# Performance work log

Hardware: AMD Instinct MI355X
Metric: run time of the kernel (lower is better)

The kernel has to match this reference:

```python
import jax, jax.numpy as jnp
from jax import lax

D_MODEL = 1024
BATCH = 8
SEQ = 4096
DEPTH = 2
DEC_BATCH = 16
DEC_SEQ = 2048

D_FF = 2816
BLOCK = 128
SGU_WIDTH = 512
SGU_GROUPS = 4
SGU_GROUP_DIM = SGU_WIDTH // SGU_GROUPS
HEAD_DIM = 64
ATT_HEADS = 8
ATT_KV_HEADS = 2
ATT_REP = ATT_HEADS // ATT_KV_HEADS
WINDOW = 128
ROPE_THETA = 500000.0
ROPE_DIM = HEAD_DIM // 4
AB_IN = 2 * SGU_WIDTH + (ATT_HEADS + 2 * ATT_KV_HEADS) * HEAD_DIM
AB_OUT = SGU_WIDTH + ATT_HEADS * HEAD_DIM
NA_HEADS = 16
NA_WIDTH = NA_HEADS * HEAD_DIM
NA_KH = 8
NA_KW = 16
GRID_W = 64
EPS = 1e-6
NEG_INF = -1e30


def rmsnorm(x, g):
    x32 = x.astype(jnp.float32)
    y = x32 * lax.rsqrt(jnp.mean(x32 * x32, axis=-1, keepdims=True) + EPS)
    return y.astype(x.dtype) * g


def layer_norm(x, g, b):
    x32 = x.astype(jnp.float32)
    mu = jnp.mean(x32, axis=-1, keepdims=True)
    var = jnp.mean(jnp.square(x32 - mu), axis=-1, keepdims=True)
    y = (x32 - mu) * lax.rsqrt(var + EPS)
    return y.astype(x.dtype) * g + b


def swiglu(h, wg, wu, wd):
    return (jax.nn.silu(h @ wg) * (h @ wu)) @ wd


def rope_partial(x):
    L = x.shape[1]
    inv = jnp.power(ROPE_THETA, -jnp.arange(0, ROPE_DIM, 2, dtype=jnp.float32) / ROPE_DIM)
    ang = jnp.arange(L, dtype=jnp.float32)[:, None] * inv[None, :]
    cos = jnp.cos(ang)[None, :, None, :]
    sin = jnp.sin(ang)[None, :, None, :]
    xr = x[..., :ROPE_DIM].astype(jnp.float32)
    x1, x2 = xr[..., :ROPE_DIM // 2], xr[..., ROPE_DIM // 2:]
    rot = jnp.concatenate([x1 * cos - x2 * sin, x2 * cos + x1 * sin], axis=-1).astype(x.dtype)
    return jnp.concatenate([rot, x[..., ROPE_DIM:]], axis=-1)


def window_gqa(q, k, v, sink):
    B, L = q.shape[0], q.shape[1]
    nb = L // BLOCK
    qb = q.reshape(B, nb, BLOCK, ATT_KV_HEADS, ATT_REP, HEAD_DIM)
    pad = ((0, 0), (BLOCK, BLOCK), (0, 0), (0, 0))
    kp = jnp.pad(k, pad).reshape(B, nb + 2, BLOCK, ATT_KV_HEADS, HEAD_DIM)
    vp = jnp.pad(v, pad).reshape(B, nb + 2, BLOCK, ATT_KV_HEADS, HEAD_DIM)
    kw = jnp.concatenate([kp[:, :-2], kp[:, 1:-1], kp[:, 2:]], axis=2)
    vw = jnp.concatenate([vp[:, :-2], vp[:, 1:-1], vp[:, 2:]], axis=2)
    s = jnp.einsum('bnqgrd,bnkgd->bngrqk', qb, kw).astype(jnp.float32) * (HEAD_DIM ** -0.5)
    qpos = jnp.arange(nb)[:, None] * BLOCK + jnp.arange(BLOCK)[None, :]
    kpos = (jnp.arange(nb)[:, None] - 1) * BLOCK + jnp.arange(3 * BLOCK)[None, :]
    rel = kpos[:, None, :] - qpos[:, :, None]
    valid = (jnp.abs(rel) <= WINDOW) & (kpos[:, None, :] >= 0) & (kpos[:, None, :] < L)
    s = jnp.where(valid[None, :, None, None], s, NEG_INF)
    sink_b = sink.astype(jnp.float32).reshape(ATT_KV_HEADS, ATT_REP)[None, None, :, :, None, None]
    sink_b = jnp.broadcast_to(sink_b, s.shape[:-1] + (1,))
    p = jax.nn.softmax(jnp.concatenate([s, sink_b], axis=-1), axis=-1)[..., :-1]
    o = jnp.einsum('bngrqk,bnkgd->bnqgrd', p.astype(v.dtype), vw)
    return o.reshape(B, L, ATT_HEADS * HEAD_DIM)


def neighbourhood_attn(q, k, v, rpb):
    B, L = q.shape[0], q.shape[1]
    rows = L // GRID_W
    kh = min(NA_KH, rows)
    qg = q.reshape(B, rows, GRID_W, NA_HEADS, HEAD_DIM)
    kg = k.reshape(B, rows, GRID_W, NA_HEADS, HEAD_DIM)
    vg = v.reshape(B, rows, GRID_W, NA_HEADS, HEAD_DIM)
    col_start = jnp.clip(jnp.arange(GRID_W) - NA_KW // 2, 0, GRID_W - NA_KW)
    col_idx = col_start[:, None] + jnp.arange(NA_KW)[None, :]
    dc = col_idx - jnp.arange(GRID_W)[:, None] + (NA_KW - 1)
    row_start = jnp.clip(jnp.arange(rows) - kh // 2, 0, rows - kh)

    def one_row(args):
        r, rs, q_row = args
        k_band = lax.dynamic_slice_in_dim(kg, rs, kh, axis=1)
        v_band = lax.dynamic_slice_in_dim(vg, rs, kh, axis=1)
        k_win = k_band[:, :, col_idx]
        v_win = v_band[:, :, col_idx]
        dr = rs + jnp.arange(kh) - r + (NA_KH - 1)
        bias = rpb[:, dr][:, :, dc]
        s = jnp.einsum('bchd,bacjhd->bhcaj', q_row, k_win).astype(jnp.float32) * (HEAD_DIM ** -0.5)
        s = s + jnp.transpose(bias, (0, 2, 1, 3)).astype(jnp.float32)[None]
        p = jax.nn.softmax(s.reshape(B, NA_HEADS, GRID_W, kh * NA_KW), axis=-1)
        p = p.reshape(B, NA_HEADS, GRID_W, kh, NA_KW).astype(v.dtype)
        return jnp.einsum('bhcaj,bacjhd->bchd', p, v_win)

    out = lax.map(one_row, (jnp.arange(rows), row_start, jnp.transpose(qg, (1, 0, 2, 3, 4))))
    return jnp.transpose(out, (1, 0, 2, 3, 4)).reshape(B, L, NA_WIDTH)


def mixer_ab(h, w_in, sgu_ln_g, sgu_ln_b, sgu_w, sgu_b, sink, w_out):
    B, L, _ = h.shape
    z = h @ w_in
    zs = jax.nn.gelu(z[..., :2 * SGU_WIDTH], approximate=False)
    u, vh = zs[..., :SGU_WIDTH], zs[..., SGU_WIDTH:]
    vh = layer_norm(vh, sgu_ln_g, sgu_ln_b)
    nc = L // BLOCK
    vh = vh.reshape(B, nc, BLOCK, SGU_GROUPS, SGU_GROUP_DIM)
    vmix = jnp.einsum('gij,bnjgc->bnigc', sgu_w, vh) + jnp.transpose(sgu_b)[None, None, :, :, None]
    a_out = u * vmix.reshape(B, L, SGU_WIDTH)
    o = 2 * SGU_WIDTH
    q = z[..., o:o + ATT_HEADS * HEAD_DIM].reshape(B, L, ATT_HEADS, HEAD_DIM)
    o = o + ATT_HEADS * HEAD_DIM
    k = z[..., o:o + ATT_KV_HEADS * HEAD_DIM].reshape(B, L, ATT_KV_HEADS, HEAD_DIM)
    o = o + ATT_KV_HEADS * HEAD_DIM
    v = z[..., o:o + ATT_KV_HEADS * HEAD_DIM].reshape(B, L, ATT_KV_HEADS, HEAD_DIM)
    b_out = window_gqa(rope_partial(q), rope_partial(k), v, sink)
    return jnp.concatenate([a_out, b_out], axis=-1) @ w_out


def mixer_c(h, w_qkv, rpb, w_out):
    B, L, _ = h.shape
    qkv = (h @ w_qkv).reshape(B, L, 3, NA_HEADS, HEAD_DIM)
    o = neighbourhood_attn(qkv[:, :, 0], qkv[:, :, 1], qkv[:, :, 2], rpb)
    return o @ w_out


def even_layer(x, f1_n, f1_g, f1_u, f1_d, mix_n, w_in, sgu_ln_g, sgu_ln_b, sgu_w, sgu_b, sink, w_out,
               f2_n, f2_g, f2_u, f2_d):
    x = x + 0.5 * swiglu(rmsnorm(x, f1_n), f1_g, f1_u, f1_d)
    x = x + mixer_ab(rmsnorm(x, mix_n), w_in, sgu_ln_g, sgu_ln_b, sgu_w, sgu_b, sink, w_out)
    x = x + 0.5 * swiglu(rmsnorm(x, f2_n), f2_g, f2_u, f2_d)
    return x


def odd_layer(x, f1_n, f1_g, f1_u, f1_d, mix_n, w_qkv, rpb, w_out, f2_n, f2_g, f2_u, f2_d):
    x = x + 0.5 * swiglu(rmsnorm(x, f1_n), f1_g, f1_u, f1_d)
    x = x + mixer_c(rmsnorm(x, mix_n), w_qkv, rpb, w_out)
    x = x + 0.5 * swiglu(rmsnorm(x, f2_n), f2_g, f2_u, f2_d)
    return x


def trunk(x, layer_params, final_norm):
    for layer in range(DEPTH):
        if layer % 2 == 0:
            x = even_layer(x, *layer_params[layer])
        else:
            x = odd_layer(x, *layer_params[layer])
    return rmsnorm(x, final_norm)


def _w(key, shape, fan_in):
    return jax.random.normal(key, shape, jnp.float32) * (fan_in ** -0.5)


def _gain(key, shape):
    return 1.0 + 0.02 * jax.random.normal(key, shape, jnp.float32)


def setup_inputs(seed: int = 0) -> dict:
    key = jax.random.key(seed)
    ks = jax.random.split(key, 40)
    d = {}
    d['x_prompt'] = jax.random.normal(ks[0], (BATCH, SEQ, D_MODEL), jnp.float32)
    d['x_sample'] = jax.random.normal(ks[1], (DEC_BATCH, DEC_SEQ, D_MODEL), jnp.float32)
    d['l0_ffn1_norm'] = _gain(ks[2], (D_MODEL,))
    d['l0_ffn1_w_gate'] = _w(ks[3], (D_MODEL, D_FF), D_MODEL)
    d['l0_ffn1_w_up'] = _w(ks[4], (D_MODEL, D_FF), D_MODEL)
    d['l0_ffn1_w_down'] = _w(ks[5], (D_FF, D_MODEL), D_FF)
    d['l0_mix_norm'] = _gain(ks[6], (D_MODEL,))
    d['l0_w_in'] = _w(ks[7], (D_MODEL, AB_IN), D_MODEL)
    d['l0_sgu_ln_g'] = _gain(ks[8], (SGU_WIDTH,))
    d['l0_sgu_ln_b'] = 0.02 * jax.random.normal(ks[9], (SGU_WIDTH,), jnp.float32)
    d['l0_sgu_w'] = _w(ks[10], (SGU_GROUPS, BLOCK, BLOCK), BLOCK)
    d['l0_sgu_b'] = _gain(ks[11], (SGU_GROUPS, BLOCK))
    d['l0_sink'] = 0.5 * jax.random.normal(ks[12], (ATT_HEADS,), jnp.float32)
    d['l0_w_out'] = _w(ks[13], (AB_OUT, D_MODEL), AB_OUT)
    d['l0_ffn2_norm'] = _gain(ks[14], (D_MODEL,))
    d['l0_ffn2_w_gate'] = _w(ks[15], (D_MODEL, D_FF), D_MODEL)
    d['l0_ffn2_w_up'] = _w(ks[16], (D_MODEL, D_FF), D_MODEL)
    d['l0_ffn2_w_down'] = _w(ks[17], (D_FF, D_MODEL), D_FF)
    d['l1_ffn1_norm'] = _gain(ks[18], (D_MODEL,))
    d['l1_ffn1_w_gate'] = _w(ks[19], (D_MODEL, D_FF), D_MODEL)
    d['l1_ffn1_w_up'] = _w(ks[20], (D_MODEL, D_FF), D_MODEL)
    d['l1_ffn1_w_down'] = _w(ks[21], (D_FF, D_MODEL), D_FF)
    d['l1_mix_norm'] = _gain(ks[22], (D_MODEL,))
    d['l1_w_qkv'] = _w(ks[23], (D_MODEL, 3 * NA_WIDTH), D_MODEL)
    d['l1_rpb'] = 0.5 * jax.random.normal(ks[24], (NA_HEADS, 2 * NA_KH - 1, 2 * NA_KW - 1), jnp.float32)
    d['l1_w_out'] = _w(ks[25], (NA_WIDTH, D_MODEL), NA_WIDTH)
    d['l1_ffn2_norm'] = _gain(ks[26], (D_MODEL,))
    d['l1_ffn2_w_gate'] = _w(ks[27], (D_MODEL, D_FF), D_MODEL)
    d['l1_ffn2_w_up'] = _w(ks[28], (D_MODEL, D_FF), D_MODEL)
# ... rest of the reference not shown
```

## Files before the change

kernel.hip:

```cpp
#include <hip/hip_runtime.h>
#include <hip/hip_cooperative_groups.h>
#include <cstdio>
#include <cstdint>
namespace cg = cooperative_groups;

#ifndef MK_SINGLE
#define MK_SINGLE 1
#endif

#define GAS __attribute__((address_space(1)))
namespace pg8 {
#define PG8_LAS __attribute__((address_space(3)))
typedef unsigned short bf16_t;
typedef short bf16x8 __attribute__((ext_vector_type(8)));
typedef float f32x4 __attribute__((ext_vector_type(4)));
typedef unsigned u32x4 __attribute__((ext_vector_type(4)));
constexpr int BM = 256, BK = 64, HALF = 128, HTB = HALF * BK * 2  , STAGE_BYTES = 8 * HTB, NXCD = 8, WGM = 8;

__host__ __device__ __forceinline__ int lds_byte(int r, int c) { const int st = (r >> 4) * 2 + (c >> 5), rr = r & 15, cc = c & 31, ob = rr * 64 + cc * 2; return st * 1024 + (ob ^ (((ob >> 9) & 1) << 5)); }
__host__ __device__ __forceinline__ void stage_rc(int b, int& R, int& C) { const int st = b / 1024, sb = b % 1024, swz = sb ^ (((sb >> 9) & 1) << 5); R = (st >> 1) * 16 + swz / 64; C = (st & 1) * 32 + (swz % 64) / 2; }
__host__ __device__ __forceinline__ int perm32(int rho) { const int n = rho >> 4, i = rho & 15; return 8 * (i >> 2) + 4 * n + (i & 3); }

struct Unit { int pm, pn; };
struct Gemm { const bf16_t* A; const bf16_t* Bt; int M, N, K; int tiledA; };
// ... 6 lines not shown
        int wgid = (int)L; { const int q = nwg / NXCD, r = nwg % NXCD, xcd = wgid % NXCD, off = wgid / NXCD; wgid = (xcd < r ? xcd * (q + 1) : r * (q + 1) + (xcd - r) * q) + off; }
        const int nig = WGM * nN, gid = wgid / nig, fm = gid * WGM, gsz = (nM - fm) < WGM ? (nM - fm) : WGM;
        u.pm = fm + ((wgid % nig) % gsz); u.pn = (wgid % nig) / gsz; return true;
    }
    __device__ __forceinline__ void a_ready(const Unit&) const {}
    __device__ __forceinline__ void done(const Unit&) const {}
};
__device__ __forceinline__ unsigned cvt_pk_bf16(float lo, float hi) { unsigned r; asm volatile("v_cvt_pk_bf16_f32 %0, %1, %2" : "=v"(r) : "v"(lo), "v"(hi)); return r; }
typedef float f32x2 __attribute__((ext_vector_type(2)));
__device__ __forceinline__ f32x2 gelu_pk(f32x2 v) {
    const f32x2 av = __builtin_elementwise_abs(v), d = av * 0.2316418882f + 1.0f;
    f32x2 t; t.x = __builtin_amdgcn_rcpf(d.x); t.y = __builtin_amdgcn_rcpf(d.y);
    f32x2 q = t * 0.5307027145f + (-0.7265760135f); q = q * t + 0.7107068705f; q = q * t + (-0.142248368f); q = q * t + 0.127414796f; q = q * t;
    const f32x2 s = (v * v) * (-0.72134752044f);
    f32x2 e; e.x = __builtin_amdgcn_exp2f(s.x); e.y = __builtin_amdgcn_exp2f(s.y);
    const f32x2 m = v * (q * e), r = v - m;
    f32x2 o; o.x = v.x < 0.f ? m.x : r.x; o.y = v.y < 0.f ? m.y : r.y; return o;
}

__device__ __forceinline__ unsigned pk_bf16(float lo, float hi) { typedef __bf16 bf2 __attribute__((ext_vector_type(2))); f32x2 v = {lo, hi}; bf2 b = __builtin_convertvector(v, bf2); return __builtin_bit_cast(unsigned, b); }
__device__ __forceinline__ float silu_mul(float g, float u) { return g * __builtin_amdgcn_rcpf(1.0f + __builtin_amdgcn_exp2f(-1.4426950408889634f * g)) * u; }

struct EpiSwiGLU {
    static constexpr bool PERM = true, AFTER_DRAIN = false;
    bf16_t* H; int ldh; const PG8_LAS float* rl;
    __device__ __forceinline__ void operator()(const f32x4 (&acc)[2][2][4][2], const Unit& u, int wr, int wc, int fr, int fq, int ui) const {
        const int row0 = u.pm * BM + wr * 64 + fr, col0 = u.pn * HALF + wc * 32 + 8 * fq;
        const PG8_LAS float* rp = rl + ui * 256 + wr * 64 + fr;
#pragma unroll
        for (int ai = 0; ai < 2; ++ai)
#pragma unroll
            for (int m = 0; m < 4; ++m) {
                bf16_t* p = H + ((size_t)(2 * u.pm + ai) * (ldh >> 5) + 4 * u.pn + wc) * 4096 + (wr * 64 + m * 16 + fr) * 32 + 8 * fq;
                const float rr = rp[ai * HALF + m * 16], c1 = -1.4426950408889634f * rr, ic2 = __builtin_amdgcn_rcpf(rr * rr);
                f32x4 hv[2];
#pragma unroll
                for (int n = 0; n < 2; ++n) {
                    const f32x4 g = acc[ai][0][m][n], uu = acc[ai][1][m][n];
                    f32x4 e = g * c1;
                    e = (f32x4){__builtin_amdgcn_exp2f(e[0]), __builtin_amdgcn_exp2f(e[1]), __builtin_amdgcn_exp2f(e[2]), __builtin_amdgcn_exp2f(e[3])};
                    const f32x4 d = e * ic2 + ic2;
                    const f32x4 r = {__builtin_amdgcn_rcpf(d[0]), __builtin_amdgcn_rcpf(d[1]), __builtin_amdgcn_rcpf(d[2]), __builtin_amdgcn_rcpf(d[3])};
                    hv[n] = (g * uu) * r;
                }
                u32x4 w;
                w.x = pk_bf16(hv[0][0], hv[0][1]); w.y = pk_bf16(hv[0][2], hv[0][3]); w.z = pk_bf16(hv[1][0], hv[1][1]); w.w = pk_bf16(hv[1][2], hv[1][3]);
                __builtin_nontemporal_store(w, (GAS u32x4*)p);
            }
    }
};
struct EpiResidual {
    static constexpr bool PERM = true, AFTER_DRAIN = false;
    float scale; bf16_t* XB; float* SSP; bf16_t* XBo;
    __device__ __forceinline__ void operator()(const f32x4 (&acc)[2][2][4][2], const Unit& u, int wr, int wc, int fr, int fq, int ui) const {
        const int row0 = u.pm * BM + wr * 64 + fr;
#pragma unroll
        for (int ai = 0; ai < 2; ++ai) {
            u32x4 xb[4][2];
#pragma unroll
            for (int m = 0; m < 4; ++m)
#pragma unroll
                for (int bj = 0; bj < 2; ++bj) xb[m][bj] = *(const GAS u32x4*)(XB + ((size_t)(2 * u.pm + ai) * 32 + 8 * u.pn + 4 * bj + wc) * 4096 + (wr * 64 + m * 16 + fr) * 32 + 8 * fq);
#pragma unroll
            for (int m = 0; m < 4; ++m) {
                const int row = row0 + ai * HALF + m * 16;
                float ss = 0.f;
#pragma unroll
                for (int bj = 0; bj < 2; ++bj) {
                    const u32x4 b = xb[m][bj];
                    const f32x4 a0 = {__builtin_bit_cast(float, b.x << 16), __builtin_bit_cast(float, b.x & 0xffff0000u), __builtin_bit_cast(float, b.y << 16), __builtin_bit_cast(float, b.y & 0xffff0000u)};
                    const f32x4 a1 = {__builtin_bit_cast(float, b.z << 16), __builtin_bit_cast(float, b.z & 0xffff0000u), __builtin_bit_cast(float, b.w << 16), __builtin_bit_cast(float, b.w & 0xffff0000u)};
                    const f32x4 o0 = a0 + acc[ai][bj][m][0] * scale, o1 = a1 + acc[ai][bj][m][1] * scale;
                    ss += (o0[0] * o0[0] + o0[1] * o0[1]) + (o0[2] * o0[2] + o0[3] * o0[3]) + (o1[0] * o1[0] + o1[1] * o1[1]) + (o1[2] * o1[2] + o1[3] * o1[3]);
                    u32x4 w; w.x = pk_bf16(o0[0], o0[1]); w.y = pk_bf16(o0[2], o0[3]); w.z = pk_bf16(o1[0], o1[1]); w.w = pk_bf16(o1[2], o1[3]);
                    *(GAS u32x4*)(XBo + ((size_t)(2 * u.pm + ai) * 32 + 8 * u.pn + 4 * bj + wc) * 4096 + (wr * 64 + m * 16 + fr) * 32 + 8 * fq) = w;
                }
// ... 173 lines not shown
constexpr float EPS = 1e-6f, LOG2E = 1.4426950408889634f, C2 = 0.125f * 1.4426950408889634f;
constexpr size_t MiB = 1u << 20;
constexpr int MT = 2 * MH;
constexpr size_t WS_ROPE_C = 1 * MiB, WS_ROPE_S = 1 * MiB + 131072, WS_SGUW = 1 * MiB + 524288;
constexpr size_t WS_WGU = 2 * MiB, WGU_STRIDE = 11 * MiB;
constexpr size_t WS_WD = 46 * MiB, WD_STRIDE = 5 * MiB + 524288;
constexpr size_t WS_WIN = 68 * MiB, WS_WOUT0 = 72 * MiB, WS_WQKV = 74 * MiB, WS_WOUT1 = 80 * MiB;
constexpr size_t WS_XN = 0;
constexpr size_t WS_BIG = 128 * MiB;
constexpr size_t WS_AB = WS_BIG + 224 * MiB;
constexpr size_t WS_KV = WS_BIG + 64 * MiB;
constexpr size_t WS_CTL = 480 * MiB;
constexpr size_t WS_SSP = 481 * MiB;
constexpr size_t WS_END = 485 * MiB;
constexpr int RL_OFF = 131072, RL_UNITS = 24;
constexpr int MISC_OFF = RL_OFF + RL_UNITS * 1024;
constexpr int LDS_BYTES = MISC_OFF + 64;
constexpr int NPHASES = 19;

DI float bf2f(unsigned short v) { return __builtin_bit_cast(float, (unsigned)v << 16); }
DI float bflo(unsigned v) { return __builtin_bit_cast(float, v << 16); }
DI float bfhi(unsigned v) { return __builtin_bit_cast(float, v & 0xffff0000u); }
DI float wave_sum(float v) {
#pragma unroll
    for (int o = 1; o < 64; o <<= 1) v += __shfl_xor(v, o);
    return v;
}
DI int clampi(int v, int lo, int hi) { return v < lo ? lo : (v > hi ? hi : v); }
DI int crow(int reg, int h) { return (reg & 3) + 8 * (reg >> 2) + 4 * h; }
DI size_t toff(size_t row, int col, int nslab) { return ((row >> 7) * nslab + (col >> 5)) * 4096 + (row & 127) * 32 + (col & 31); }
#define LDS_BARRIER() do { asm volatile("s_waitcnt lgkmcnt(0)" ::: "memory"); __builtin_amdgcn_s_barrier(); asm volatile("" ::: "memory"); } while (0)
#define MFMA32(a, b, c) __builtin_amdgcn_mfma_f32_32x32x16_bf16((a), (b), (c), 0, 0, 0)
DI s16x4 tr_read(LAS const char* p) { return __builtin_bit_cast(s16x4, __builtin_amdgcn_ds_read_tr16_b64_v4i16((LAS s16x4*)p)); }
typedef float f32x8 __attribute__((ext_vector_type(8)));
DI float hsum16(const f32x16& t) {
    const f32x8 a = __builtin_shufflevector(t, t, 0, 1, 2, 3, 4, 5, 6, 7) + __builtin_shufflevector(t, t, 8, 9, 10, 11, 12, 13, 14, 15);
    const f32x4 b = __builtin_shufflevector(a, a, 0, 1, 2, 3) + __builtin_shufflevector(a, a, 4, 5, 6, 7);
    const f32x2 c = __builtin_shufflevector(b, b, 0, 1) + __builtin_shufflevector(b, b, 2, 3);
    return c.x + c.y;
}
DI bf16x8 pack8(const f32x16& x, int s) {
    u32x4 p; p.x = pk_bf16(x[8 * s], x[8 * s + 1]); p.y = pk_bf16(x[8 * s + 2], x[8 * s + 3]); p.z = pk_bf16(x[8 * s + 4], x[8 * s + 5]); p.w = pk_bf16(x[8 * s + 6], x[8 * s + 7]);
    return __builtin_bit_cast(bf16x8, p);
}

DI void p0_transpose_item(const float* W, int K, int N, bf16_t* WT, int mode, LAS float* scr, int item, int lane, const float* gain = nullptr) {
    const int nblk = N / 32, kb = item / nblk, nb = item % nblk, k0 = 64 * kb, n0 = 32 * nb;
    const int drow0 = mode == 0 ? n0 : (256 * (n0 >> 7) + (n0 & 127) + (mode == 2 ? 128 : 0));
#pragma unroll 8
    for (int i = 0; i < 32; ++i) { const int kk = 2 * i + (lane >> 5); scr[kk * 33 + (lane & 31)] = ((const GAS float*)W)[(size_t)(k0 + kk) * N + n0 + (lane & 31)] * (gain ? ((const GAS float*)gain)[k0 + kk] : 1.0f); }
    asm volatile("s_waitcnt lgkmcnt(0)" ::: "memory");
    const int c = lane & 7;
#pragma unroll
    for (int j = 0; j < 4; ++j) { const int n = (lane >> 3) + 8 * j; const LAS float* s = scr + (8 * c) * 33 + n;
        u32x4 o; o.x = pk_bf16(s[0 * 33], s[1 * 33]); o.y = pk_bf16(s[2 * 33], s[3 * 33]); o.z = pk_bf16(s[4 * 33], s[5 * 33]); o.w = pk_bf16(s[6 * 33], s[7 * 33]);
        *(GAS u32x4*)(WT + (size_t)(drow0 + n) * K + k0 + 8 * c) = o; }
    asm volatile("s_waitcnt lgkmcnt(0)" ::: "memory");
}

struct Args { const float* in[31]; float* out; unsigned char* ws; int ph_lo, ph_hi; };

typedef const __attribute__((address_space(4))) char* kargp0_t;
#define A_IN(k) ((const float*)(*(const unsigned long long volatile __attribute__((address_space(4)))*)((kargp0_t)__builtin_amdgcn_kernarg_segment_ptr() + 8 * (k))))
DI void p0_phase(unsigned char* ws  , LAS unsigned char* lds, int gw, int NGW, int wave, int lane, int gtid, int gthreads) {
    LAS float* scr = (LAS float*)(lds + wave * 16384);
    constexpr int I_FF = 16 * 88;
    constexpr int I_IN = 16 * 56, I_O = 16 * 32, I_QKV = 16 * 96;
    constexpr int NITEMS = 12 * I_FF + I_IN + 2 * I_O + I_QKV;
    for (int it = gw; it < NITEMS; it += NGW) {
        int r = it; bool done = false;
#pragma unroll
        for (int f = 0; f < 4; ++f) {
            const int nf = (f == 0 ? 2 : (f == 1 ? 14 : (f == 2 ? 18 : 26)));
            bf16_t* wgu = (bf16_t*)(ws + WS_WGU + f * WGU_STRIDE); bf16_t* wd = (bf16_t*)(ws + WS_WD + f * WD_STRIDE);
            if (!done && r < I_FF) { p0_transpose_item(A_IN(nf + 1), DM, DFF, wgu, 1, scr, r, lane, A_IN(nf)); done = true; } r -= I_FF;
            if (!done && r >= 0 && r < I_FF) { p0_transpose_item(A_IN(nf + 2), DM, DFF, wgu, 2, scr, r, lane, A_IN(nf)); done = true; } r -= I_FF;
            if (!done && r >= 0 && r < I_FF) { p0_transpose_item(A_IN(nf + 3), DFF, DM, wd, 0, scr, r, lane); done = true; } r -= I_FF;
        }
        if (!done && r >= 0 && r < I_IN) { p0_transpose_item(A_IN(7), DM, ZW, (bf16_t*)(ws + WS_WIN), 0, scr, r, lane, A_IN(6)); done = true; } r -= I_IN;
        if (!done && r >= 0 && r < I_O) { p0_transpose_item(A_IN(13), DM, DM, (bf16_t*)(ws + WS_WOUT0), 0, scr, r, lane); done = true; } r -= I_O;
        if (!done && r >= 0 && r < I_QKV) { p0_transpose_item(A_IN(23), DM, QKVW, (bf16_t*)(ws + WS_WQKV), 0, scr, r, lane, A_IN(22)); done = true; } r -= I_QKV;
        if (!done && r >= 0 && r < I_O) { p0_transpose_item(A_IN(25), DM, DM, (bf16_t*)(ws + WS_WOUT1), 0, scr, r, lane); done = true; }
    }
    float* rc = (float*)(ws + WS_ROPE_C); float* rs = (float*)(ws + WS_ROPE_S);
    for (int i = gtid; i < 4096 * 8; i += gthreads) {
        const int pos = i >> 3, k = i & 7;
        const float inv = powf(500000.0f, -(float)(2 * k) / 16.0f);
        const float ang = (float)pos * inv;
// ... 47 lines not shown
#pragma unroll
        for (int j = 0; j < 8; ++j) {
            if (ok[j]) {
                float s = (a[j].x + a[j].y) + (a[j].z + a[j].w) + (b[j].x + b[j].y) + (b[j].z + b[j].w);
                s += __shfl_xor(s, 1);
                if (!(tid & 1)) rl[(i0 + j) * 256 + (tid >> 1)] = 1.0f / sqrtf(s * (1.f / DM) + EPS);
            }
        }
    }
    __syncthreads();
}

template <class SF>
DI void attn_tile(f32x16& o0, f32x16& o1, float& m, float& l, const bf16x8 (&q)[4], LAS const char* Kt, LAS const char* Vt, int lane, SF sfun) {
    const int r = lane & 31, h = lane >> 5;
    f32x16 st;
#pragma unroll
    for (int i = 0; i < 16; ++i) st[i] = 0.f;
    {
        LAS const char* kp = Kt + r * 128; const int sw = r & 7;
#pragma unroll
        for (int s = 0; s < 4; ++s) { const bf16x8 kf = *(LAS const bf16x8*)(kp + (((2 * s + h) ^ sw) << 4)); st = MFMA32(kf, q[s], st); }
    }
    float mx = -1e30f;
#pragma unroll
    for (int i = 0; i < 16; ++i) { st[i] = sfun(i, st[i]); mx = fmaxf(mx, st[i]); }
    mx = fmaxf(mx, __shfl_xor(mx, 32));
    if (__any(mx > m + 8.0f)) {
        const float mn = fmaxf(m, mx), alpha = __builtin_amdgcn_exp2f(m - mn); m = mn;
        l *= alpha;
#pragma unroll
        for (int i = 0; i < 16; ++i) { o0[i] *= alpha; o1[i] *= alpha; }
    }
    st = st - m;
#pragma unroll
    for (int i = 0; i < 16; ++i) st[i] = __builtin_amdgcn_exp2f(st[i]);
    l += hsum16(st);
    const int blk = (lane >> 4) & 1, q4 = (lane & 15) >> 2, p = lane & 3, rsw = 4 * h + q4;
#pragma unroll
    for (int s = 0; s < 2; ++s) {
        const bf16x8 pb = pack8(st, s);
        LAS const char* vrow = Vt + (16 * s + 4 * h + q4) * 128 + 8 * (p & 1);
#pragma unroll
        for (int dt = 0; dt < 2; ++dt) {
            const int ch = ((4 * dt + 2 * blk + (p >> 1)) ^ rsw) << 4;
            const s16x4 lo = tr_read(vrow + ch), hi = tr_read(vrow + 8 * 128 + ch);
            const bf16x8 vf = __builtin_shufflevector(lo, hi, 0, 1, 2, 3, 4, 5, 6, 7);
            if (dt == 0) o0 = MFMA32(vf, pb, o0); else o1 = MFMA32(vf, pb, o1);
        }
    }
}
template <class SF0, class SF1>
DI void attn_tile2(f32x16& o0, f32x16& o1, float& m, float& l, const bf16x8 (&q)[4], LAS const char* K0, LAS const char* V0, LAS const char* K1, LAS const char* V1, int lane, SF0 f0, SF1 f1) {
    const int r = lane & 31, h = lane >> 5;
    f32x16 sa, sb;
#pragma unroll
    for (int i = 0; i < 16; ++i) { sa[i] = 0.f; sb[i] = 0.f; }
    {
        const int sw = r & 7; LAS const char* kp0 = K0 + r * 128; LAS const char* kp1 = K1 + r * 128;
#pragma unroll
        for (int s = 0; s < 4; ++s) {
            const int co = (((2 * s + h) ^ sw) << 4);
            const bf16x8 ka = *(LAS const bf16x8*)(kp0 + co), kb = *(LAS const bf16x8*)(kp1 + co);
            sa = MFMA32(ka, q[s], sa); sb = MFMA32(kb, q[s], sb);
        }
    }
    sa = f0(sa); sb = f1(sb);
    float mx = -1e30f;
#pragma unroll
    for (int i = 0; i < 16; ++i) mx = fmaxf(fmaxf(mx, sa[i]), sb[i]);
    mx = fmaxf(mx, __shfl_xor(mx, 32));
    if (__any(mx > m + 8.0f)) {
        const float mn = fmaxf(m, mx), alpha = __builtin_amdgcn_exp2f(m - mn); m = mn;
        l *= alpha;
#pragma unroll
        for (int i = 0; i < 16; ++i) { o0[i] *= alpha; o1[i] *= alpha; }
    }
    sa = sa - m; sb = sb - m;
#pragma unroll
    for (int i = 0; i < 16; ++i) { sa[i] = __builtin_amdgcn_exp2f(sa[i]); sb[i] = __builtin_amdgcn_exp2f(sb[i]); }
    l += hsum16(sa + sb);
    const int blk = (lane >> 4) & 1, q4 = (lane & 15) >> 2, p = lane & 3, rsw = 4 * h + q4;
#pragma unroll
    for (int s = 0; s < 2; ++s) {
        const bf16x8 fa = pack8(sa, s), fb = pack8(sb, s);
        const int ro = (16 * s + 4 * h + q4) * 128 + 8 * (p & 1);
#pragma unroll
        for (int dt = 0; dt < 2; ++dt) {
            const int ch = ((4 * dt + 2 * blk + (p >> 1)) ^ rsw) << 4;
            const s16x4 alo = tr_read(V0 + ro + ch), ahi = tr_read(V0 + ro + 8 * 128 + ch), blo = tr_read(V1 + ro + ch), bhi = tr_read(V1 + ro + 8 * 128 + ch);
            const bf16x8 vfa = __builtin_shufflevector(alo, ahi, 0, 1, 2, 3, 4, 5, 6, 7), vfb = __builtin_shufflevector(blo, bhi, 0, 1, 2, 3, 4, 5, 6, 7);
            if (dt == 0) { o0 = MFMA32(vfa, fa, o0); o0 = MFMA32(vfb, fb, o0); } else { o1 = MFMA32(vfa, fa, o1); o1 = MFMA32(vfb, fb, o1); }
        }
    }
}
DI void attn_store(const f32x16& o0, const f32x16& o1, float inv_l, bf16_t* orow  , int h) {
#pragma unroll
    for (int i4 = 0; i4 < 4; ++i4) {
        u32x2 w0, w1;
        w0.x = pk_bf16(o0[4 * i4] * inv_l, o0[4 * i4 + 1] * inv_l); w0.y = pk_bf16(o0[4 * i4 + 2] * inv_l, o0[4 * i4 + 3] * inv_l);
        w1.x = pk_bf16(o1[4 * i4] * inv_l, o1[4 * i4 + 1] * inv_l); w1.y = pk_bf16(o1[4 * i4 + 2] * inv_l, o1[4 * i4 + 3] * inv_l);
        *(GAS u32x2*)(orow + 8 * i4 + 4 * h) = w0; *(GAS u32x2*)(orow + 4096 + 8 * i4 + 4 * h) = w1;
    }
}
DI void rope16(u32x4& a, u32x4& b, const float* rc, const float* rs, int pos) {
    const f32x4 c0 = *(const GAS f32x4*)(rc + pos * 8), c1 = *(const GAS f32x4*)(rc + pos * 8 + 4), s0 = *(const GAS f32x4*)(rs + pos * 8), s1 = *(const GAS f32x4*)(rs + pos * 8 + 4);
    const float cs[8] = {c0.x, c0.y, c0.z, c0.w, c1.x, c1.y, c1.z, c1.w}, sn[8] = {s0.x, s0.y, s0.z, s0.w, s1.x, s1.y, s1.z, s1.w};
    const unsigned av[4] = {a.x, a.y, a.z, a.w}, bv[4] = {b.x, b.y, b.z, b.w};
    unsigned ao[4], bo[4];
#pragma unroll
    for (int j = 0; j < 4; ++j) {
        const float x1l = bflo(av[j]), x1h = bfhi(av[j]), x2l = bflo(bv[j]), x2h = bfhi(bv[j]);
        ao[j] = pk_bf16(x1l * cs[2 * j] - x2l * sn[2 * j], x1h * cs[2 * j + 1] - x2h * sn[2 * j + 1]);
        bo[j] = pk_bf16(x2l * cs[2 * j] + x1l * sn[2 * j], x2h * cs[2 * j + 1] + x1h * sn[2 * j + 1]);
// ... 18 lines not shown
        *(LAS u32x4*)(Vs + kr * 128 + c0) = v0; *(LAS u32x4*)(Vs + kr * 128 + c1) = v1;
    }
    __syncthreads();
#pragma unroll 1
    for (int qq = 0; qq < 2; ++qq) {
        const int qi = 2 * w + qq, r4 = qi >> 2, qt = qi & 3, head = 4 * g + r4;
        const int qpos = 128 * n + 32 * qt + r;
        const size_t qr_ = (size_t)(rowbase + b * L + qpos);
        bf16x8 q[4];
#pragma unroll
        for (int s = 0; s < 4; ++s) q[s] = *(const GAS bf16x8*)(Z + toff(qr_, 1024 + 64 * head + 16 * s + 8 * h, ZW / 32));
        {
            const u32x4 mine = __builtin_bit_cast(u32x4, q[0]);
            u32x4 oth; oth.x = __shfl_xor(mine.x, 32); oth.y = __shfl_xor(mine.y, 32); oth.z = __shfl_xor(mine.z, 32); oth.w = __shfl_xor(mine.w, 32);
            const f32x4 c0 = *(const GAS f32x4*)(rc + qpos * 8), c1 = *(const GAS f32x4*)(rc + qpos * 8 + 4), s0 = *(const GAS f32x4*)(rs + qpos * 8), s1 = *(const GAS f32x4*)(rs + qpos * 8 + 4);
            const float cs[8] = {c0.x, c0.y, c0.z, c0.w, c1.x, c1.y, c1.z, c1.w}, sn[8] = {s0.x, s0.y, s0.z, s0.w, s1.x, s1.y, s1.z, s1.w};
            const unsigned mv[4] = {mine.x, mine.y, mine.z, mine.w}, ov[4] = {oth.x, oth.y, oth.z, oth.w};
            const float sg = h ? 1.f : -1.f; unsigned res[4];
#pragma unroll
            for (int j = 0; j < 4; ++j) res[j] = pk_bf16(bflo(mv[j]) * cs[2 * j] + sg * bflo(ov[j]) * sn[2 * j], bfhi(mv[j]) * cs[2 * j + 1] + sg * bfhi(ov[j]) * sn[2 * j + 1]);
            q[0] = __builtin_bit_cast(bf16x8, (u32x4){res[0], res[1], res[2], res[3]});
        }
        f32x16 o0, o1;
#pragma unroll
        for (int i = 0; i < 16; ++i) { o0[i] = 0.f; o1[i] = 0.f; }
        float m = -1e30f, l = 0.f;
        {
            const int nb = L / 128;
            const int dk_lo = n == 0 ? (4 - qt > 0 ? 4 - qt : 0) : 0, dk_hi = n == nb - 1 ? (7 - qt < 8 ? 7 - qt : 8) : 8;
            if (dk_lo == 0) attn_tile(o0, o1, m, l, q, Ks + qt * 4096, Vs + qt * 4096, lane, [&](int i, float s) { return crow(i, h) >= r ? s * C2 : -1e30f; });
            int d = dk_lo > 1 ? dk_lo : 1; const int de = dk_hi < 7 ? dk_hi : 7;
#pragma unroll 1
            for (; d + 1 <= de; d += 2) { const int kt = qt + d;
                attn_tile2(o0, o1, m, l, q, Ks + kt * 4096, Vs + kt * 4096, Ks + (kt + 1) * 4096, Vs + (kt + 1) * 4096, lane, [&](f32x16 s) { return s * C2; }, [&](f32x16 s) { return s * C2; }); }
            if (d <= de) attn_tile(o0, o1, m, l, q, Ks + (qt + d) * 4096, Vs + (qt + d) * 4096, lane, [&](int i, float s) { return s * C2; });
            if (dk_hi == 8) attn_tile(o0, o1, m, l, q, Ks + (qt + 8) * 4096, Vs + (qt + 8) * 4096, lane, [&](int i, float s) { return crow(i, h) <= r ? s * C2 : -1e30f; });
        }
        const float lt = l + __shfl_xor(l, 32) + __builtin_amdgcn_exp2f(((const GAS float*)sink)[head] * LOG2E - m);
        attn_store(o0, o1, 1.0f / lt, AB + toff(qr_, 512 + 64 * head, DM / 32), h);
    }
    __syncthreads();
}

constexpr int SGU_PITCH = 1040;
DI void sgu_unit(LAS unsigned char* ldsu, const bf16_t* Z, bf16_t* AB, const bf16_t* SW, const float* sgu_b, const float* ln_g, const float* ln_b, int t0, int tid) {
    LAS char* lds = (LAS char*)ldsu;
    const int lane = tid & 63, w = tid >> 6, r = lane & 31, h = lane >> 5;
    const int g = w >> 1, chf = w & 1;
    const bf16_t* wg = SW + (size_t)g * 128 * 128 + (size_t)r * 128 + 8 * h;
    {
        const f32x4 g0 = *(const GAS f32x4*)(ln_g + 8 * lane), g1 = *(const GAS f32x4*)(ln_g + 8 * lane + 4), b0 = *(const GAS f32x4*)(ln_b + 8 * lane), b1 = *(const GAS f32x4*)(ln_b + 8 * lane + 4);
#pragma unroll 1
        for (int tb = 0; tb < 16; tb += 8) {
        u32x4 zv[8];
#pragma unroll
        for (int t = 0; t < 8; ++t) zv[t] = *(const GAS u32x4*)(Z + toff((size_t)(t0 + 16 * w + tb + t), 512 + 8 * lane, ZW / 32));
#pragma unroll
        for (int t = 0; t < 8; ++t) {
            const int tok = 16 * w + tb + t;
            f32x4 x0 = {bflo(zv[t].x), bfhi(zv[t].x), bflo(zv[t].y), bfhi(zv[t].y)}, x1 = {bflo(zv[t].z), bfhi(zv[t].z), bflo(zv[t].w), bfhi(zv[t].w)};
            const float mu = wave_sum((x0.x + x0.y) + (x0.z + x0.w) + (x1.x + x1.y) + (x1.z + x1.w)) * (1.f / 512.f);
            x0 = x0 - mu; x1 = x1 - mu;
            const float var = wave_sum((x0.x * x0.x + x0.y * x0.y) + (x0.z * x0.z + x0.w * x0.w) + (x1.x * x1.x + x1.y * x1.y) + (x1.z * x1.z + x1.w * x1.w)) * (1.f / 512.f);
            const float rstd = 1.0f / sqrtf(var + EPS);
            const f32x4 y0 = x0 * rstd * g0 + b0, y1 = x1 * rstd * g1 + b1;
            u32x4 o; o.x = pk_bf16(y0.x, y0.y); o.y = pk_bf16(y0.z, y0.w); o.z = pk_bf16(y1.x, y1.y); o.w = pk_bf16(y1.z, y1.w);
            *(LAS u32x4*)(lds + tok * SGU_PITCH + 16 * lane) = o;
// ... 33 lines not shown
        }
        bf16_t* orow = AB + toff((size_t)(t0 + tok), 128 * g + 64 * chf, DM / 32) + 4 * h;
#pragma unroll
        for (int ct = 0; ct < 2; ++ct)
#pragma unroll
            for (int i4 = 0; i4 < 4; ++i4) {
                const u32x2 u2 = uu[ct][i4];
                u32x2 o; o.x = pk_bf16(bflo(u2.x) * (acc[ct][4 * i4] + bias), bfhi(u2.x) * (acc[ct][4 * i4 + 1] + bias));
                o.y = pk_bf16(bflo(u2.y) * (acc[ct][4 * i4 + 2] + bias), bfhi(u2.y) * (acc[ct][4 * i4 + 3] + bias));
                *(GAS u32x2*)(orow + 4096 * ct + 8 * i4) = o;
            }
    }
    __syncthreads();
}

DI void na_unit(LAS unsigned char* ldsu, bf16_t* QO  , const bf16_t* KV  , const float* rpb, int b, int hh, int rg, int L, int tid) {
    LAS char* lds = (LAS char*)ldsu;
    const int lane = tid & 63, w = tid >> 6, r = lane & 31, h = lane >> 5;
    const int rows = L / 64, r0 = 4 * rg;
    const int lo = clampi(r0 - 4, 0, rows - 8), hiE = clampi(r0 - 1, 0, rows - 8) + 8;
    LAS float* rpbL = (LAS float*)(lds + 65536);
    for (int i = tid; i < 15 * 128; i += NTHREADS) { const int dr = i >> 7, dc = (i & 127) - 48; rpbL[i] = (dc >= 0 && dc < 31) ? ((const GAS float*)rpb)[hh * 465 + dr * 31 + dc] * LOG2E : 0.f; }
    const int cg = w & 3, qrA = r0 + 2 * (w >> 2);
    const int qr = qrA + (r >> 4), c = 16 * cg + (r & 15), rsb = clampi(qr - 4, 0, rows - 8), cs = clampi(c - 8, 0, 48);
    const int cs0 = clampi(16 * cg - 8, 0, 32), rsA = clampi(qrA - 4, 0, rows - 8), rsB = clampi(qrA - 3, 0, rows - 8);
    const size_t tokq = (size_t)b * L + 64 * qr + c;
    bf16x8 q[4];
#pragma unroll
    for (int s = 0; s < 4; ++s) q[s] = *(const GAS bf16x8*)(QO + toff(tokq, 64 * hh + 16 * s + 8 * h, DM / 32));
    f32x16 o0, o1;
#pragma unroll
    for (int i = 0; i < 16; ++i) { o0[i] = 0.f; o1[i] = 0.f; }
    float m = -1e30f, l = 0.f;
    f32x16 madd;
#pragma unroll
    for (int i = 0; i < 16; ++i) { const int kcol = cs0 + crow(i, h); madd[i] = (kcol >= cs && kcol < cs + 16) ? 0.f : -1e30f; }
    const int kc = tid >> 3, chunk = tid & 7;
    constexpr int KVW = 2048;
    (void)KVW;
#define NA_KOFF(row_) toff((size_t)b * L + 64 * (row_) + kc, 64 * hh + 8 * chunk, 64)
    const int stoff = kc * 128 + ((chunk ^ (kc & 7)) << 4);
    u32x4 kreg[4], vreg[4];
#pragma unroll
    for (int j = 0; j < 4; ++j) if (lo + j < hiE) { const bf16_t* kp_ = KV + NA_KOFF(lo + j); kreg[j] = *(const GAS u32x4*)kp_; vreg[j] = *(const GAS u32x4*)(kp_ + 131072); }
    int cur = 0;
#pragma unroll 1
    for (int base = lo; base < hiE; base += 4) {
#pragma unroll
        for (int j = 0; j < 4; j += 2) {
            const int kr = base + j;
            if (kr < hiE) {
                LAS char* Kb = lds + cur * 32768; LAS char* Vb = Kb + 8192;
                *(LAS u32x4*)(Kb + stoff) = kreg[j]; *(LAS u32x4*)(Vb + stoff) = vreg[j];
                if (kr + 1 < hiE) { *(LAS u32x4*)(Kb + 16384 + stoff) = kreg[j + 1]; *(LAS u32x4*)(Vb + 16384 + stoff) = vreg[j + 1]; }
                LDS_BARRIER();
                if (kr + 4 < hiE) { const bf16_t* kp_ = KV + NA_KOFF(kr + 4); kreg[j] = *(const GAS u32x4*)kp_; vreg[j] = *(const GAS u32x4*)(kp_ + 131072); }
                if (kr + 5 < hiE) { const bf16_t* kp_ = KV + NA_KOFF(kr + 5); kreg[j + 1] = *(const GAS u32x4*)kp_; vreg[j + 1] = *(const GAS u32x4*)(kp_ + 131072); }
                if (kr + 1 >= rsA && kr < rsB + 8) {
                    LAS const float* brow0 = rpbL + clampi(kr - qr + 7, 0, 14) * 128 + 63 - c + cs0 + 4 * h;
                    LAS const float* brow1 = rpbL + clampi(kr + 1 - qr + 7, 0, 14) * 128 + 63 - c + cs0 + 4 * h;
                    const float radd0 = (kr >= rsb && kr < rsb + 8) ? 0.f : -1e30f, radd1 = (kr + 1 >= rsb && kr + 1 < rsb + 8) ? 0.f : -1e30f;
                    attn_tile2(o0, o1, m, l, q, Kb + cs0 * 128, Vb + cs0 * 128, Kb + 16384 + cs0 * 128, Vb + 16384 + cs0 * 128, lane,
                        [&](f32x16 s) { f32x16 bv;
#pragma unroll
                            for (int i = 0; i < 16; ++i) bv[i] = brow0[(i & 3) + 8 * (i >> 2)];
                            return s * C2 + (bv + (madd + radd0)); },
                        [&](f32x16 s) { f32x16 bv;
#pragma unroll
                            for (int i = 0; i < 16; ++i) bv[i] = brow1[(i & 3) + 8 * (i >> 2)];
                            return s * C2 + (bv + (madd + radd1)); });
                }
                cur ^= 1;
            }
        }
    }
    const float lt = l + __shfl_xor(l, 32);
    attn_store(o0, o1, 1.0f / lt, QO + toff(tokq, 64 * hh, DM / 32), h);
    __syncthreads();
}

#define XB_TMO      128
#define XB_XCNT(j)  (256  + 64 * (j))
#define XB_XSUB(j)  (1280 + 64 * (j))
#define XB_XGEN(j)  (2304 + 64 * (j))
#define XB_TOP      3328
#define XB_TOPGEN   3392
#define XCD_BAR_WORDS 3456
#define XB_SPIN_CAP (1u << 18)

__device__ __forceinline__ unsigned xb_ld(unsigned* p)              { return __hip_atomic_load(p, __ATOMIC_RELAXED, __HIP_MEMORY_SCOPE_AGENT); }
__device__ __forceinline__ unsigned xb_add(unsigned* p, unsigned v) { return __hip_atomic_fetch_add(p, v, __ATOMIC_RELAXED, __HIP_MEMORY_SCOPE_AGENT); }
__device__ __forceinline__ unsigned xb_xcc_id() { return (unsigned)__builtin_amdgcn_s_getreg((3 << 11) | 20) & 0xFu; }
#define XB_SPIN(cond, bar) do { unsigned _sp = 0; while (cond) { __builtin_amdgcn_s_sleep(1); \
    if ((++_sp & 255u) == 0u) { if (xb_ld(&(bar)[XB_TMO])) break; if (_sp > XB_SPIN_CAP) { atomicAdd(&(bar)[XB_TMO], 1u); break; } } } } while (0)

struct XcdBarrier {
    unsigned* bar; unsigned x;
    volatile LAS unsigned* st;
};

__device__ __forceinline__ XcdBarrier xcd_barrier_post(unsigned* bar, volatile LAS unsigned* st) {
    XcdBarrier b; b.bar = bar; b.x = xb_xcc_id(); b.st = st;
    if (threadIdx.x == 0) (void)xb_add(&bar[XB_XCNT(b.x)], 1u);
// ... 185 lines not shown
```

Measured before the change: 5.636 ms.

## Rework SwiGLU epilogue math, gain load, and attention score/exp loops to scalar form

The SwiGLU epilogue computes the denominator as e+1 and multiplies by rr*rr afterwards, which drops one rcp per row. The weight-transpose prologue now reads the gain once per lane as vectors instead of once per element. The attention tile helpers apply the score transform element by element through (i, s) lambdas and fuse the exp with the running sum, replacing the hsum16 tree reduction. The neighbourhood-attention bias now uses fmaf with a scalar mask array. These are micro-optimizations of instruction count and register pressure, and the serial sum trades away the tree reduction's short dependency chain.

```diff
diff --git a/kernel.hip b/kernel.hip
--- a/kernel.hip
+++ b/kernel.hip
@@ -62,16 +62,16 @@
 #pragma unroll
             for (int m = 0; m < 4; ++m) {
                 bf16_t* p = H + ((size_t)(2 * u.pm + ai) * (ldh >> 5) + 4 * u.pn + wc) * 4096 + (wr * 64 + m * 16 + fr) * 32 + 8 * fq;
-                const float rr = rp[ai * HALF + m * 16], c1 = -1.4426950408889634f * rr, ic2 = __builtin_amdgcn_rcpf(rr * rr);
+                const float rr = rp[ai * HALF + m * 16], c1 = -1.4426950408889634f * rr, c2 = rr * rr;
                 f32x4 hv[2];
 #pragma unroll
                 for (int n = 0; n < 2; ++n) {
                     const f32x4 g = acc[ai][0][m][n], uu = acc[ai][1][m][n];
                     f32x4 e = g * c1;
                     e = (f32x4){__builtin_amdgcn_exp2f(e[0]), __builtin_amdgcn_exp2f(e[1]), __builtin_amdgcn_exp2f(e[2]), __builtin_amdgcn_exp2f(e[3])};
-                    const f32x4 d = e * ic2 + ic2;
+                    const f32x4 d = e + 1.0f;
                     const f32x4 r = {__builtin_amdgcn_rcpf(d[0]), __builtin_amdgcn_rcpf(d[1]), __builtin_amdgcn_rcpf(d[2]), __builtin_amdgcn_rcpf(d[3])};
-                    hv[n] = (g * uu) * r;
+                    hv[n] = (g * uu) * (r * c2);
                 }
                 u32x4 w;
                 w.x = pk_bf16(hv[0][0], hv[0][1]); w.y = pk_bf16(hv[0][2], hv[0][3]); w.z = pk_bf16(hv[1][0], hv[1][1]); w.w = pk_bf16(hv[1][2], hv[1][3]);
@@ -311,13 +311,6 @@
 #define LDS_BARRIER() do { asm volatile("s_waitcnt lgkmcnt(0)" ::: "memory"); __builtin_amdgcn_s_barrier(); asm volatile("" ::: "memory"); } while (0)
 #define MFMA32(a, b, c) __builtin_amdgcn_mfma_f32_32x32x16_bf16((a), (b), (c), 0, 0, 0)
 DI s16x4 tr_read(LAS const char* p) { return __builtin_bit_cast(s16x4, __builtin_amdgcn_ds_read_tr16_b64_v4i16((LAS s16x4*)p)); }
-typedef float f32x8 __attribute__((ext_vector_type(8)));
-DI float hsum16(const f32x16& t) {
-    const f32x8 a = __builtin_shufflevector(t, t, 0, 1, 2, 3, 4, 5, 6, 7) + __builtin_shufflevector(t, t, 8, 9, 10, 11, 12, 13, 14, 15);
-    const f32x4 b = __builtin_shufflevector(a, a, 0, 1, 2, 3) + __builtin_shufflevector(a, a, 4, 5, 6, 7);
-    const f32x2 c = __builtin_shufflevector(b, b, 0, 1) + __builtin_shufflevector(b, b, 2, 3);
-    return c.x + c.y;
-}
 DI bf16x8 pack8(const f32x16& x, int s) {
     u32x4 p; p.x = pk_bf16(x[8 * s], x[8 * s + 1]); p.y = pk_bf16(x[8 * s + 2], x[8 * s + 3]); p.z = pk_bf16(x[8 * s + 4], x[8 * s + 5]); p.w = pk_bf16(x[8 * s + 6], x[8 * s + 7]);
     return __builtin_bit_cast(bf16x8, p);
@@ -327,12 +320,14 @@
     const int nblk = N / 32, kb = item / nblk, nb = item % nblk, k0 = 64 * kb, n0 = 32 * nb;
     const int drow0 = mode == 0 ? n0 : (256 * (n0 >> 7) + (n0 & 127) + (mode == 2 ? 128 : 0));
 #pragma unroll 8
-    for (int i = 0; i < 32; ++i) { const int kk = 2 * i + (lane >> 5); scr[kk * 33 + (lane & 31)] = ((const GAS float*)W)[(size_t)(k0 + kk) * N + n0 + (lane & 31)] * (gain ? ((const GAS float*)gain)[k0 + kk] : 1.0f); }
+    for (int i = 0; i < 32; ++i) { const int kk = 2 * i + (lane >> 5); scr[kk * 33 + (lane & 31)] = ((const GAS float*)W)[(size_t)(k0 + kk) * N + n0 + (lane & 31)]; }
     asm volatile("s_waitcnt lgkmcnt(0)" ::: "memory");
     const int c = lane & 7;
+    f32x4 ga = {1.f, 1.f, 1.f, 1.f}, gb = ga;
+    if (gain) { ga = *(const GAS f32x4*)(gain + k0 + 8 * c); gb = *(const GAS f32x4*)(gain + k0 + 8 * c + 4); }
 #pragma unroll
     for (int j = 0; j < 4; ++j) { const int n = (lane >> 3) + 8 * j; const LAS float* s = scr + (8 * c) * 33 + n;
-        u32x4 o; o.x = pk_bf16(s[0 * 33], s[1 * 33]); o.y = pk_bf16(s[2 * 33], s[3 * 33]); o.z = pk_bf16(s[4 * 33], s[5 * 33]); o.w = pk_bf16(s[6 * 33], s[7 * 33]);
+        u32x4 o; o.x = pk_bf16(s[0 * 33] * ga.x, s[1 * 33] * ga.y); o.y = pk_bf16(s[2 * 33] * ga.z, s[3 * 33] * ga.w); o.z = pk_bf16(s[4 * 33] * gb.x, s[5 * 33] * gb.y); o.w = pk_bf16(s[6 * 33] * gb.z, s[7 * 33] * gb.w);
         *(GAS u32x4*)(WT + (size_t)(drow0 + n) * K + k0 + 8 * c) = o; }
     asm volatile("s_waitcnt lgkmcnt(0)" ::: "memory");
 }
@@ -446,10 +441,10 @@
 #pragma unroll
         for (int i = 0; i < 16; ++i) { o0[i] *= alpha; o1[i] *= alpha; }
     }
-    st = st - m;
-#pragma unroll
-    for (int i = 0; i < 16; ++i) st[i] = __builtin_amdgcn_exp2f(st[i]);
-    l += hsum16(st);
+    float ps = 0.f;
+#pragma unroll
+    for (int i = 0; i < 16; ++i) { st[i] = __builtin_amdgcn_exp2f(st[i] - m); ps += st[i]; }
+    l += ps;
     const int blk = (lane >> 4) & 1, q4 = (lane & 15) >> 2, p = lane & 3, rsw = 4 * h + q4;
 #pragma unroll
     for (int s = 0; s < 2; ++s) {
@@ -479,10 +474,9 @@
             sa = MFMA32(ka, q[s], sa); sb = MFMA32(kb, q[s], sb);
         }
     }
-    sa = f0(sa); sb = f1(sb);
     float mx = -1e30f;
 #pragma unroll
-    for (int i = 0; i < 16; ++i) mx = fmaxf(fmaxf(mx, sa[i]), sb[i]);
+    for (int i = 0; i < 16; ++i) { sa[i] = f0(i, sa[i]); sb[i] = f1(i, sb[i]); mx = fmaxf(fmaxf(mx, sa[i]), sb[i]); }
     mx = fmaxf(mx, __shfl_xor(mx, 32));
     if (__any(mx > m + 8.0f)) {
         const float mn = fmaxf(m, mx), alpha = __builtin_amdgcn_exp2f(m - mn); m = mn;
@@ -490,10 +484,10 @@
 #pragma unroll
         for (int i = 0; i < 16; ++i) { o0[i] *= alpha; o1[i] *= alpha; }
     }
-    sa = sa - m; sb = sb - m;
-#pragma unroll
-    for (int i = 0; i < 16; ++i) { sa[i] = __builtin_amdgcn_exp2f(sa[i]); sb[i] = __builtin_amdgcn_exp2f(sb[i]); }
-    l += hsum16(sa + sb);
+    float ps = 0.f;
+#pragma unroll
+    for (int i = 0; i < 16; ++i) { sa[i] = __builtin_amdgcn_exp2f(sa[i] - m); sb[i] = __builtin_amdgcn_exp2f(sb[i] - m); ps += sa[i] + sb[i]; }
+    l += ps;
     const int blk = (lane >> 4) & 1, q4 = (lane & 15) >> 2, p = lane & 3, rsw = 4 * h + q4;
 #pragma unroll
     for (int s = 0; s < 2; ++s) {
@@ -578,7 +572,7 @@
             int d = dk_lo > 1 ? dk_lo : 1; const int de = dk_hi < 7 ? dk_hi : 7;
 #pragma unroll 1
             for (; d + 1 <= de; d += 2) { const int kt = qt + d;
-                attn_tile2(o0, o1, m, l, q, Ks + kt * 4096, Vs + kt * 4096, Ks + (kt + 1) * 4096, Vs + (kt + 1) * 4096, lane, [&](f32x16 s) { return s * C2; }, [&](f32x16 s) { return s * C2; }); }
+                attn_tile2(o0, o1, m, l, q, Ks + kt * 4096, Vs + kt * 4096, Ks + (kt + 1) * 4096, Vs + (kt + 1) * 4096, lane, [&](int i, float s) { return s * C2; }, [&](int i, float s) { return s * C2; }); }
             if (d <= de) attn_tile(o0, o1, m, l, q, Ks + (qt + d) * 4096, Vs + (qt + d) * 4096, lane, [&](int i, float s) { return s * C2; });
             if (dk_hi == 8) attn_tile(o0, o1, m, l, q, Ks + (qt + 8) * 4096, Vs + (qt + 8) * 4096, lane, [&](int i, float s) { return crow(i, h) <= r ? s * C2 : -1e30f; });
         }
@@ -678,7 +672,7 @@
 #pragma unroll
     for (int i = 0; i < 16; ++i) { o0[i] = 0.f; o1[i] = 0.f; }
     float m = -1e30f, l = 0.f;
-    f32x16 madd;
+    float madd[16];
 #pragma unroll
     for (int i = 0; i < 16; ++i) { const int kcol = cs0 + crow(i, h); madd[i] = (kcol >= cs && kcol < cs + 16) ? 0.f : -1e30f; }
     const int kc = tid >> 3, chunk = tid & 7;
@@ -707,14 +701,8 @@
                     LAS const float* brow1 = rpbL + clampi(kr + 1 - qr + 7, 0, 14) * 128 + 63 - c + cs0 + 4 * h;
                     const float radd0 = (kr >= rsb && kr < rsb + 8) ? 0.f : -1e30f, radd1 = (kr + 1 >= rsb && kr + 1 < rsb + 8) ? 0.f : -1e30f;
                     attn_tile2(o0, o1, m, l, q, Kb + cs0 * 128, Vb + cs0 * 128, Kb + 16384 + cs0 * 128, Vb + 16384 + cs0 * 128, lane,
-                        [&](f32x16 s) { f32x16 bv;
-#pragma unroll
-                            for (int i = 0; i < 16; ++i) bv[i] = brow0[(i & 3) + 8 * (i >> 2)];
-                            return s * C2 + (bv + (madd + radd0)); },
-                        [&](f32x16 s) { f32x16 bv;
-#pragma unroll
-                            for (int i = 0; i < 16; ++i) bv[i] = brow1[(i & 3) + 8 * (i >> 2)];
-                            return s * C2 + (bv + (madd + radd1)); });
+                        [&](int i, float s) { return fmaf(s, C2, brow0[(i & 3) + 8 * (i >> 2)]) + (madd[i] + radd0); },
+                        [&](int i, float s) { return fmaf(s, C2, brow1[(i & 3) + 8 * (i >> 2)]) + (madd[i] + radd1); });
                 }
                 cur ^= 1;
             }
```

Result: no change. 5.562 ms (-1.3%).
